# Kernel optimization log

Measured on AMD Instinct MI355X. Metric: run time of the kernel, lower is better.

The kernel has to match this reference:

```python
"""Hybrid bidirectional encoder block (Hymba-style parallel head groups).

One trunk layer, applied with shared weights to two request groups:
  x_prompt (BATCH, SEQ, D_MODEL), p_prompt (DEPTH, BATCH, SEQ, 256)
  x_sample (DEC_BATCH, DEC_SEQ, D_MODEL), p_sample (DEPTH, DEC_BATCH, DEC_SEQ, 256)
Returns (y_prompt (BATCH, SEQ, D_MODEL), y_sample (DEC_BATCH, DEC_SEQ, D_MODEL)).

Layer:
  n  = RMSNorm(h)
  one combined input projection -> columns split among
     group A: GQA (8 q heads, 2 kv heads), per-head RMS q/k norm, 2-D axial rotary,
              bidirectional, swept in 128-query blocks
     group B: 2-D neighbourhood attention (8 heads), min(8,ROWS) x 16 clamped window,
              key/value rows gathered per query grid row, learned 2-D relative bias
  per-group output RMSNorm, concat, one output projection, residual add
  gated MLP with centred depthwise conv (width 3) on the up-projection, residual add
  per-layer input embedding: h += sigmoid(RMSNorm(h) W_g) * (p[i] W_ple)
  final RMSNorm
"""
import math
import jax, jax.numpy as jnp
from jax import lax
import numpy as np

D_MODEL = 1024
BATCH = 32
SEQ = 2048
DEPTH = 1
DEC_BATCH = 4
DEC_SEQ = 4096

HEAD_DIM = 64
N_Q_A = 8
N_KV_A = 2
GROUP_A = N_Q_A // N_KV_A
N_HEADS_B = 8
WIDTH_A = N_Q_A * HEAD_DIM
WIDTH_B = N_HEADS_B * HEAD_DIM
MIX_WIDTH = WIDTH_A + WIDTH_B
KV_WIDTH_A = N_KV_A * HEAD_DIM
IN_PROJ_WIDTH = WIDTH_A + 2 * KV_WIDTH_A + 3 * WIDTH_B
Q_BLOCK = 128
GRID_W = 64
ROPE_AXIS_DIM = HEAD_DIM // 2
ROPE_THETA = 10000.0
NA_KH = 8
NA_KW = 16
D_FF = 2816
CONV_W = 3
PLE_DIM = 256
EPS = 1e-6


def _rmsnorm(x, g):
    x32 = x.astype(jnp.float32)
    y = x32 * lax.rsqrt(jnp.mean(x32 * x32, axis=-1, keepdims=True) + EPS)
    return (y * g.astype(jnp.float32)).astype(x.dtype)


def _rope_tables(seq):
    t = jnp.arange(seq)
    row = (t // GRID_W).astype(jnp.float32)
    col = (t % GRID_W).astype(jnp.float32)
    freqs = ROPE_THETA ** (-jnp.arange(0, ROPE_AXIS_DIM, 2, dtype=jnp.float32) / ROPE_AXIS_DIM)
    ang_r = row[:, None] * freqs[None]
    ang_c = col[:, None] * freqs[None]
    return jnp.cos(ang_r), jnp.sin(ang_r), jnp.cos(ang_c), jnp.sin(ang_c)


def _rotate(x, cos, sin):
    cos = cos[None, :, None, :].astype(x.dtype)
    sin = sin[None, :, None, :].astype(x.dtype)
    x1, x2 = jnp.split(x, 2, axis=-1)
    return jnp.concatenate([x1 * cos - x2 * sin, x2 * cos + x1 * sin], axis=-1)


def _axial_rope(x, tables):
    cos_r, sin_r, cos_c, sin_c = tables
    xr, xc = x[..., :ROPE_AXIS_DIM], x[..., ROPE_AXIS_DIM:]
    return jnp.concatenate([_rotate(xr, cos_r, sin_r), _rotate(xc, cos_c, sin_c)], axis=-1)


def _gqa_blocked(q, k, v):
    b, s, _, dh = q.shape
    nb = s // Q_BLOCK
    scale = 1.0 / math.sqrt(dh)
    qb = q.reshape(b, nb, Q_BLOCK, N_KV_A, GROUP_A, dh).transpose(1, 0, 2, 3, 4, 5)

    def block(qblk):
        sc = jnp.einsum('bqkgd,bskd->bkgqs', qblk, k, preferred_element_type=jnp.float32) * scale
        p = jax.nn.softmax(sc, axis=-1).astype(v.dtype)
        return jnp.einsum('bkgqs,bskd->bqkgd', p, v)

    o = lax.map(block, qb)
    return o.transpose(1, 0, 2, 3, 4, 5).reshape(b, s, WIDTH_A)


def _neighbourhood_attention(q, k, v, rpb):
    b, s, h, dh = q.shape
    rows = s // GRID_W
    kh = min(NA_KH, rows)
    scale = 1.0 / math.sqrt(dh)
    qg = q.reshape(b, rows, GRID_W, h, dh)
    kg = k.reshape(b, rows, GRID_W, h, dh)
    vg = v.reshape(b, rows, GRID_W, h, dh)
    r_idx = jnp.arange(rows)
    r_start = jnp.clip(r_idx - kh // 2, 0, rows - kh)
    c = jnp.arange(GRID_W)
    c_start = jnp.clip(c - NA_KW // 2, 0, GRID_W - NA_KW)
    kc = c
    col_ok = (kc[None, :] >= c_start[:, None]) & (kc[None, :] < c_start[:, None] + NA_KW)
    dc_idx = jnp.clip(kc[None, :] - c[:, None] + NA_KW - 1, 0, 2 * NA_KW - 2)
    rpb_c = rpb[:, :, dc_idx].astype(jnp.float32)

    def row_fn(args):
        r, r0, q_row = args
        k_strip = lax.dynamic_slice_in_dim(kg, r0, kh, axis=1)
        v_strip = lax.dynamic_slice_in_dim(vg, r0, kh, axis=1)
        dr_idx = r0 + jnp.arange(kh) - r + NA_KH - 1
        bias = rpb_c[:, dr_idx].transpose(0, 2, 1, 3)
        sc = jnp.einsum('bqhd,bikhd->bhqik', q_row, k_strip,
                        preferred_element_type=jnp.float32) * scale + bias[None]
        sc = jnp.where(col_ok[None, None, :, None, :], sc, -jnp.inf)
        p = jax.nn.softmax(sc.reshape(b, h, GRID_W, kh * GRID_W), axis=-1)
        p = p.reshape(b, h, GRID_W, kh, GRID_W).astype(v.dtype)
        return jnp.einsum('bhqik,bikhd->bqhd', p, v_strip)

    o = lax.map(row_fn, (r_idx, r_start, qg.transpose(1, 0, 2, 3, 4)))
    return o.transpose(1, 0, 2, 3, 4).reshape(b, s, WIDTH_B)


def _dwconv_centred(u, w, bias):
    up = jnp.pad(u, ((0, 0), (1, 1), (0, 0)))
    return up[:, :-2] * w[0] + up[:, 1:-1] * w[1] + up[:, 2:] * w[2] + bias


def _trunk(x, p, attn_norm, w_in, q_norm_a, k_norm_a, rpb_b, out_norm_a, out_norm_b,
           w_out, ffn_norm, w_up, conv_w, conv_b, w_down, ple_norm, w_ple_gate, w_ple,
           final_norm):
    b, s, _ = x.shape
    tables = _rope_tables(s)
    h = x
    for i in range(DEPTH):
        n = _rmsnorm(h, attn_norm[i])
        proj = n @ w_in[i]
        splits = np.cumsum([WIDTH_A, KV_WIDTH_A, KV_WIDTH_A, WIDTH_B, WIDTH_B])
        qa, ka, va, qb, kb, vb = jnp.split(proj, splits, axis=-1)
        qa = _rmsnorm(qa.reshape(b, s, N_Q_A, HEAD_DIM), q_norm_a[i])
        ka = _rmsnorm(ka.reshape(b, s, N_KV_A, HEAD_DIM), k_norm_a[i])
        va = va.reshape(b, s, N_KV_A, HEAD_DIM)
        qa = _axial_rope(qa, tables)
        ka = _axial_rope(ka, tables)
        out_a = _gqa_blocked(qa, ka, va)
        out_b = _neighbourhood_attention(qb.reshape(b, s, N_HEADS_B, HEAD_DIM),
                                         kb.reshape(b, s, N_HEADS_B, HEAD_DIM),
                                         vb.reshape(b, s, N_HEADS_B, HEAD_DIM), rpb_b[i])
        mixed = jnp.concatenate([_rmsnorm(out_a, out_norm_a[i]),
                                 _rmsnorm(out_b, out_norm_b[i])], axis=-1)
        h = h + mixed @ w_out[i]
        n2 = _rmsnorm(h, ffn_norm[i])
        u = _dwconv_centred(n2 @ w_up[i], conv_w[i], conv_b[i])
        a, g = jnp.split(u, 2, axis=-1)
        h = h + (a * jax.nn.gelu(g, approximate=True)) @ w_down[i]
        gate = jax.nn.sigmoid(_rmsnorm(h, ple_norm[i]) @ w_ple_gate[i])
        h = h + gate * (p[i] @ w_ple[i])
    return _rmsnorm(h, final_norm)


def setup_inputs(seed: int = 0) -> dict:
    key = jax.random.key(seed)
    ks = jax.random.split(key, 24)
    f32 = jnp.float32

    def nrm(k, shape, scale):
        return jax.random.normal(k, shape, f32) * scale

    def gain(k, shape):
        return 1.0 + 0.05 * jax.random.normal(k, shape, f32)

    return {
        "x_prompt": nrm(ks[0], (BATCH, SEQ, D_MODEL), 1.0),
        "x_sample": nrm(ks[1], (DEC_BATCH, DEC_SEQ, D_MODEL), 1.0),
        "p_prompt": nrm(ks[2], (DEPTH, BATCH, SEQ, PLE_DIM), 1.0),
        "p_sample": nrm(ks[3], (DEPTH, DEC_BATCH, DEC_SEQ, PLE_DIM), 1.0),
        "attn_norm": gain(ks[4], (DEPTH, D_MODEL)),
        "w_in": nrm(ks[5], (DEPTH, D_MODEL, IN_PROJ_WIDTH), D_MODEL ** -0.5),
        "q_norm_a": gain(ks[6], (DEPTH, HEAD_DIM)),
        "k_norm_a": gain(ks[7], (DEPTH, HEAD_DIM)),
        "rpb_b": nrm(ks[8], (DEPTH, N_HEADS_B, 2 * NA_KH - 1, 2 * NA_KW - 1), 0.1),
        "out_norm_a": gain(ks[9], (DEPTH, WIDTH_A)),
        "out_norm_b": gain(ks[10], (DEPTH, WIDTH_B)),
        "w_out": nrm(ks[11], (DEPTH, MIX_WIDTH, D_MODEL), MIX_WIDTH ** -0.5),
        "ffn_norm": gain(ks[12], (DEPTH, D_MODEL)),
        "w_up": nrm(ks[13], (DEPTH, D_MODEL, 2 * D_FF), D_MODEL ** -0.5),
        "conv_w": nrm(ks[14], (DEPTH, CONV_W, 2 * D_FF), CONV_W ** -0.5),
        "conv_b": nrm(ks[15], (DEPTH, 2 * D_FF), 0.02),
        "w_down": nrm(ks[16], (DEPTH, D_FF, D_MODEL), D_FF ** -0.5),
        "ple_norm": gain(ks[17], (DEPTH, D_MODEL)),
        "w_ple_gate": nrm(ks[18], (DEPTH, D_MODEL, D_MODEL), D_MODEL ** -0.5),
        "w_ple": nrm(ks[19], (DEPTH, PLE_DIM, D_MODEL), PLE_DIM ** -0.5),
        "final_norm": gain(ks[20], (D_MODEL,)),
    }


def reference(x_prompt, x_sample, p_prompt, p_sample, attn_norm, w_in, q_norm_a, k_norm_a,
              rpb_b, out_norm_a, out_norm_b, w_out, ffn_norm, w_up, conv_w, conv_b, w_down,
              ple_norm, w_ple_gate, w_ple, final_norm):
    y_prompt = _trunk(x_prompt, p_prompt, attn_norm, w_in, q_norm_a, k_norm_a, rpb_b,
                      out_norm_a, out_norm_b, w_out, ffn_norm, w_up, conv_w, conv_b, w_down,
                      ple_norm, w_ple_gate, w_ple, final_norm)
    y_sample = _trunk(x_sample, p_sample, attn_norm, w_in, q_norm_a, k_norm_a, rpb_b,
                      out_norm_a, out_norm_b, w_out, ffn_norm, w_up, conv_w, conv_b, w_down,
                      ple_norm, w_ple_gate, w_ple, final_norm)
    return (y_prompt, y_sample)
```

## Files before the change

### kernel.hip

```cpp
#include <hip/hip_cooperative_groups.h>
#include <hip/hip_runtime.h>
#include <cstdio>
#include <cstdint>
namespace pg8 {
#define PG8_LAS __attribute__((address_space(3)))
typedef unsigned short bf16_t;
typedef short bf16x8 __attribute__((ext_vector_type(8)));
typedef float f32x4 __attribute__((ext_vector_type(4)));
typedef unsigned u32x4 __attribute__((ext_vector_type(4)));
constexpr int BM = 256, BK = 64, HALF = 128, HTB = HALF * BK * 2  , STAGE_BYTES = 8 * HTB, NXCD = 8, WGM = 8;

__host__ __device__ __forceinline__ int lds_byte(int r, int c) { const int st = (r >> 4) * 2 + (c >> 5), rr = r & 15, cc = c & 31, ob = rr * 64 + cc * 2; return st * 1024 + (ob ^ (((ob >> 9) & 1) << 5)); }
__host__ __device__ __forceinline__ void stage_rc(int b, int& R, int& C) { const int st = b / 1024, sb = b % 1024, swz = sb ^ (((sb >> 9) & 1) << 5); R = (st >> 1) * 16 + swz / 64; C = (st & 1) * 32 + (swz % 64) / 2; }
__host__ __device__ __forceinline__ int perm32(int rho) { const int n = rho >> 4, i = rho & 15; return 8 * (i >> 2) + 4 * n + (i & 3); }

struct Unit { int pm, pn; };
struct Gemm { const bf16_t* A; const bf16_t* Bt; int M, N, K; size_t a_tstep; };

struct StaticOrder {
    int nM, nN, nwg, G, c;
    __host__ __device__ void init(int M, int N, int G_, int c_) { nM = M / BM; nN = N / BM; nwg = nM * nN; G = G_; c = c_; }
    __host__ __device__ bool next(int i, Unit& u) const {
        const long L = (long)i * G + c; if (L >= nwg) return false;
        int wgid = (int)L; { const int q = nwg / NXCD, r = nwg % NXCD, xcd = wgid % NXCD, off = wgid / NXCD; wgid = (xcd < r ? xcd * (q + 1) : r * (q + 1) + (xcd - r) * q) + off; }
// ... 155 lines not shown
        if (wid < 4) { const int cc = lane * 4, bj = cc >> 7, c = cc & 127;
            const float* src = (wid < 3 ? cw + (size_t)wid * 2 * dff : cb) + bj * dff + u.pn * HALF + c;
            __builtin_amdgcn_global_load_lds((const unsigned*)src, (PG8_LAS unsigned*)(lds + STAGE_BYTES + PF_W_OFF + par * 4096 + wid * 1024), 16, 0, 0);
        } else { const int g = u.pm * 254 - 1 + (wid - 4) * 64 + lane; const int gc = g < 0 ? 0 : (g >= Mrows ? Mrows - 1 : g);
            __builtin_amdgcn_global_load_lds((const unsigned*)(ssq + gc), (PG8_LAS unsigned*)(lds + STAGE_BYTES + PF_S_OFF + par * 1024 + (wid - 4) * 256), 4, 0, 0); }
    }
    template <bool MASKED> __device__ __forceinline__ void conv(const f32x4 (&acc)[2][2][4][2], const PG8_LAS float* Wl, const PG8_LAS float* X, int wr, int rbase, int gbase, int col, int cbase) const {
#pragma unroll
        for (int n = 0; n < 2; ++n) {
            f32x4 w[2][4];
#pragma unroll
            for (int bj = 0; bj < 2; ++bj)
#pragma unroll
                for (int k = 0; k < 4; ++k) w[bj][k] = *(const PG8_LAS f32x4*)(Wl + k * 256 + bj * HALF + col + 4 * n);
#pragma unroll
            for (int ai = 0; ai < 2; ++ai) { const int sg = 2 * ai + wr; const int slotP = (sg > 0) ? (sg - 1) * 2 + 1 : 8, slotN = (sg < 3) ? (sg + 1) * 2 : 8;
                f32x4 saved[2], haloN[2];
#pragma unroll
                for (int bj = 0; bj < 2; ++bj) { saved[bj] = *(const PG8_LAS f32x4*)(X + slotP * 256 + bj * HALF + col + 4 * n); haloN[bj] = *(const PG8_LAS f32x4*)(X + slotN * 256 + bj * HALF + col + 4 * n); }
#pragma unroll
                for (int m = 0; m < 4; ++m) { const int r = rbase + ai * HALF + m * 16, g = gbase + r;
                    f32x2 hp = (f32x2){1.f, 1.f}, hn = hp;
                    if constexpr (MASKED) { const int S = (g < 65536) ? 2048 : 4096; const int t = g & (S - 1); const float a = (t != 0) ? 1.f : 0.f, b = (t != S - 1) ? 1.f : 0.f; hp = (f32x2){a, a}; hn = (f32x2){b, b}; }
                    f32x2 y[2][2];
#pragma unroll
                    for (int bj = 0; bj < 2; ++bj) { const f32x4 cur = acc[ai][bj][m][n]; const f32x4 nx = (m < 3) ? acc[ai][bj][m < 3 ? m + 1 : 3][n] : haloN[bj];
#pragma unroll
                        for (int h2 = 0; h2 < 2; ++h2) { const int i0 = 2 * h2, i1 = 2 * h2 + 1;
                            f32x2 pin, nin;
                            pin.x = PG8_DPPF(PG8_DPPF(0.f, saved[bj][i0], 0x121, true), cur[i0], 0x111, false); pin.y = PG8_DPPF(PG8_DPPF(0.f, saved[bj][i1], 0x121, true), cur[i1], 0x111, false);
                            nin.x = PG8_DPPF(PG8_DPPF(0.f, nx[i0], 0x12f, true), cur[i0], 0x101, false);        nin.y = PG8_DPPF(PG8_DPPF(0.f, nx[i1], 0x12f, true), cur[i1], 0x101, false);
                            if constexpr (MASKED) { pin *= hp; nin *= hn; }
                            const f32x2 c2 = (f32x2){cur[i0], cur[i1]}, w0 = (f32x2){w[bj][0][i0], w[bj][0][i1]}, w1 = (f32x2){w[bj][1][i0], w[bj][1][i1]}, w2 = (f32x2){w[bj][2][i0], w[bj][2][i1]}, bb = (f32x2){w[bj][3][i0], w[bj][3][i1]};
                            y[bj][h2] = __builtin_elementwise_fma(w2, nin, __builtin_elementwise_fma(w0, pin, __builtin_elementwise_fma(w1, c2, bb))); }
                        saved[bj] = cur; }
                    u32x2 pk;
#pragma unroll
                    for (int h2 = 0; h2 < 2; ++h2) { const f32x2 a = y[0][h2], gg = y[1][h2];
                        const f32x2 g2 = gg * gg, u3 = __builtin_elementwise_fma(g2 * gg, (f32x2){0.044715f, 0.044715f}, gg), z = u3 * -2.302208198f;
                        f32x2 d; d.x = __builtin_amdgcn_exp2f(z.x); d.y = __builtin_amdgcn_exp2f(z.y); d = d + 1.0f;
                        f32x2 rc; rc.x = __builtin_amdgcn_rcpf(d.x); rc.y = __builtin_amdgcn_rcpf(d.y);
                        const f32x2 o = (a * gg) * rc;
                        pk[h2] = cvt_pk_bf16(o.x, o.y); }
                    if (r >= 1 && r <= 254 && g < Mrows) *(u32x2*)(ACT + (size_t)g * dff + cbase + 4 * n) = pk;
                    __builtin_amdgcn_sched_barrier(0); } } }
    }
    __device__ __forceinline__ void full(f32x4 (&acc)[2][2][4][2], const Unit& u, int wr_, int wc_, int fr_, int fq_, PG8_LAS unsigned char* lds, int tid_, int ui) const {
        int tid = tid_; asm volatile("" : "+v"(tid));
        const int wid = __builtin_amdgcn_readfirstlane(tid >> 6), lane = tid & 63, wr = wid >> 2, wc = wid & 3, fr = lane & 15, fq = lane >> 4; (void)wr_; (void)wc_; (void)fr_; (void)fq_;
        const int gbase = u.pm * 254 - 1, rbase = wr * 64 + fr, col = wc * 32 + 8 * fq, cbase = u.pn * HALF + col;
        const unsigned voff = (unsigned)cbase * 4u;
        const int par = ui & 1;
        const PG8_LAS float* Wl = (const PG8_LAS float*)(lds + STAGE_BYTES + PF_W_OFF + par * 4096);
        const PG8_LAS float* Sl = (const PG8_LAS float*)(lds + STAGE_BYTES + PF_S_OFF + par * 1024);
        PG8_LAS float* X = (PG8_LAS float*)(lds + STAGE_BYTES);
#pragma unroll
        for (int ai = 0; ai < 2; ++ai)
#pragma unroll
            for (int m = 0; m < 4; ++m) {
                const float rs = __builtin_amdgcn_rsqf(Sl[rbase + ai * HALF + m * 16] * (1.0f / 1024.0f) + RMS_EPS);
#pragma unroll
                for (int bj = 0; bj < 2; ++bj)
#pragma unroll
                    for (int n = 0; n < 2; ++n) { acc[ai][bj][m][n] *= rs; asm volatile("" : "+v"(acc[ai][bj][m][n])); }
                __builtin_amdgcn_sched_barrier(0); }
        if (tid < 64) *(PG8_LAS f32x4*)(X + 8 * 256 + tid * 4) = (f32x4){0.f, 0.f, 0.f, 0.f};
        if (fr == 0) {
#pragma unroll
            for (int ai = 0; ai < 2; ++ai)
#pragma unroll
                for (int bj = 0; bj < 2; ++bj)
#pragma unroll
                    for (int n = 0; n < 2; ++n) *(PG8_LAS f32x4*)(X + ((2 * ai + wr) * 2 + 0) * 256 + bj * HALF + col + 4 * n) = acc[ai][bj][0][n]; }
        if (fr == 15) {
#pragma unroll
            for (int ai = 0; ai < 2; ++ai)
#pragma unroll
                for (int bj = 0; bj < 2; ++bj)
#pragma unroll
                    for (int n = 0; n < 2; ++n) *(PG8_LAS f32x4*)(X + ((2 * ai + wr) * 2 + 1) * 256 + bj * HALF + col + 4 * n) = acc[ai][bj][3][n]; }
        asm volatile("s_waitcnt lgkmcnt(0)" ::: "memory"); __builtin_amdgcn_s_barrier(); asm volatile("" ::: "memory");
        const bool boundary = ((gbase + 256) >> 11) != (gbase >> 11);
        (void)boundary; conv<true>(acc, Wl, X, wr, rbase, gbase, col, cbase);
    }
};

template <class Epi, class Sched, bool ALIGN_EPI = false, bool SP2 = false>
__device__ __forceinline__ void gemm_phase(PG8_LAS unsigned char* lds, const Gemm g, const Sched& S, const Epi& E) {
    int tid = threadIdx.x; asm volatile("" : "+v"(tid));
    const int wid = __builtin_amdgcn_readfirstlane(tid >> 6), lane = tid & 63, wr = wid >> 2, wc = wid & 3, fr = lane & 15, fq = lane >> 4;
    const int K = g.K, nt = K / BK;
    unsigned voffA[2], voffB[2];
#pragma unroll
    for (int i = 0; i < 2; ++i) { int R, C; stage_rc(tid * 16 + i * 8192, R, C); const int Rb = Epi::PERM ? ((R & ~31) + perm32(R & 31)) : R;
        voffA[i] = (unsigned)(R * K + C) * 2u; voffB[i] = (unsigned)(Rb * K + C) * 2u; }
    const size_t kstep = (size_t)(BK * 2);
    const size_t hstep = (size_t)HALF * K * 2;
    const size_t tstep = 2 * hstep;
    const size_t tstepA = g.a_tstep ? g.a_tstep : tstep;
    const unsigned ldsw = (unsigned)wid * 1024u;
    const int aoff = lds_byte(wr * 64 + fr, fq * 8), boff = lds_byte(wc * 32 + fr, fq * 8);
#define PG8_SA(b, h) (((b) * 2 + (h)) * HTB)
#define PG8_SB(b, h) ((4 + (b) * 2 + (h)) * HTB)
#define PG8_STAGE(bufoff, gbase, voff) do { _Pragma("unroll") for (int _i = 0; _i < 2; ++_i) \
        __builtin_amdgcn_global_load_lds((const unsigned*)((const char*)(gbase) + (voff)[_i]), (PG8_LAS unsigned*)(lds + (bufoff) + ldsw + _i * 8192), 16, 0, 0); } while (0)
#define PG8_LDA(dst, b, h) do { _Pragma("unroll") for (int m = 0; m < 4; ++m) _Pragma("unroll") for (int k = 0; k < 2; ++k) dst[m][k] = *(const PG8_LAS bf16x8*)(lds + PG8_SA(b, h) + aoff + m * 2048 + k * 1024); } while (0)
#define PG8_LDB(dst, b, h) do { _Pragma("unroll") for (int n = 0; n < 2; ++n) _Pragma("unroll") for (int k = 0; k < 2; ++k) dst[n][k] = *(const PG8_LAS bf16x8*)(lds + PG8_SB(b, h) + boff + n * 2048 + k * 1024); } while (0)
#define PG8_MMA(ai, bj, At, Bt) do { __builtin_amdgcn_s_setprio(1); _Pragma("unroll") for (int m = 0; m < 4; ++m) _Pragma("unroll") for (int n = 0; n < 2; ++n) _Pragma("unroll") for (int k = 0; k < 2; ++k) \
        acc[ai][bj][m][n] = __builtin_amdgcn_mfma_f32_16x16x32_bf16(Bt[n][k], At[m][k], acc[ai][bj][m][n], 0, 0, 0); __builtin_amdgcn_s_setprio(0); } while (0)
#define PG8_WAIT_V(n) asm volatile("s_waitcnt vmcnt(" #n ")" ::: "memory")
#define PG8_WAIT_L(n) asm volatile("s_waitcnt lgkmcnt(" #n ")" ::: "memory")
#define PG8_BAR __builtin_amdgcn_s_barrier()
#define PG8_SCHED __builtin_amdgcn_sched_barrier(0)
    Unit cur, nxt; int ui = 0;
    if (!S.next(0, cur)) return;
    f32x4 acc[2][2][4][2];
#pragma unroll
    for (int a = 0; a < 2; ++a)
#pragma unroll
        for (int b = 0; b < 2; ++b)
#pragma unroll
            for (int m = 0; m < 4; ++m)
#pragma unroll
                for (int n = 0; n < 2; ++n) acc[a][b][m][n] = (f32x4){0.f, 0.f, 0.f, 0.f};
    bf16x8 At[4][2], B0[2][2], B1[2][2];
    const char* cA = (const char*)g.A + (size_t)cur.pm * tstepA; const char* cB = (const char*)g.Bt + (size_t)cur.pn * tstep;
    S.a_ready(cur);
    if constexpr (Epi::FULL) E.prefetch(lds, tid, cur, 0);
    if constexpr (Epi::MIDSCALE) E.prep(lds, tid, cur, wr, fr);
    if constexpr (SP2) {
        PG8_STAGE(PG8_SB(0, 0), cB, voffB); PG8_STAGE(PG8_SB(0, 1), cB + hstep, voffB); PG8_STAGE(PG8_SA(0, 0), cA, voffA); PG8_STAGE(PG8_SA(0, 1), cA + hstep, voffA);
        if (wr == 1) PG8_BAR;
        PG8_WAIT_V(2); PG8_BAR;
        PG8_STAGE(PG8_SB(1, 0), cB + kstep, voffB); PG8_STAGE(PG8_SA(1, 0), cA + kstep, voffA); PG8_STAGE(PG8_SB(1, 1), cB + hstep + kstep, voffB);
        PG8_WAIT_V(6); PG8_BAR;
    } else {
        PG8_STAGE(PG8_SB(0, 0), cB, voffB); PG8_STAGE(PG8_SA(0, 0), cA, voffA); PG8_STAGE(PG8_SB(0, 1), cB + hstep, voffB); PG8_STAGE(PG8_SA(0, 1), cA + hstep, voffA);
        if (wr == 1) PG8_BAR;
        PG8_WAIT_V(4); PG8_BAR;
        PG8_STAGE(PG8_SB(1, 0), cB + kstep, voffB); PG8_STAGE(PG8_SA(1, 0), cA + kstep, voffA); PG8_STAGE(PG8_SB(1, 1), cB + hstep + kstep, voffB);
        PG8_WAIT_V(6); PG8_BAR;
    }
    for (;;) {
        const bool has_next = S.next(ui + 1, nxt);
        const char* nA = has_next ? (const char*)g.A + (size_t)nxt.pm * tstepA : cA; const char* nB = has_next ? (const char*)g.Bt + (size_t)nxt.pn * tstep : cB;
        for (int t = 0; t < nt; t += 2) {
            if constexpr (Epi::MIDSCALE) { if (t == (nt >> 1)) E.midscale(acc, lds, tid); }
            const bool last = (t == nt - 2);
            const char* a1 = cA + (size_t)(t + 1) * kstep;
            const char* a2 = last ? nA : cA + (size_t)(t + 2) * kstep; const char* b2 = last ? nB : cB + (size_t)(t + 2) * kstep;
            const char* a3 = a2 + kstep; const char* b3 = b2 + kstep;
            if (last && has_next) S.a_ready(nxt);
            if constexpr (SP2) {
            PG8_LDB(B0, 0, 0); PG8_LDB(B1, 0, 1); PG8_SCHED; PG8_LDA(At, 0, 0); PG8_STAGE(PG8_SA(1, 1), a1 + hstep, voffA);
            PG8_WAIT_V(8); PG8_WAIT_L(0); PG8_BAR; PG8_MMA(0, 0, At, B0); PG8_MMA(0, 1, At, B1); PG8_BAR; PG8_SCHED;
            PG8_LDA(At, 0, 1); PG8_STAGE(PG8_SB(0, 0), b2, voffB); PG8_STAGE(PG8_SB(0, 1), b2 + hstep, voffB); PG8_STAGE(PG8_SA(0, 0), a2, voffA);
            PG8_WAIT_V(8); PG8_WAIT_L(0); PG8_BAR; PG8_MMA(1, 0, At, B0); PG8_MMA(1, 1, At, B1); PG8_BAR; PG8_SCHED;
            PG8_LDB(B0, 1, 0); PG8_LDB(B1, 1, 1); PG8_SCHED; PG8_LDA(At, 1, 0); PG8_STAGE(PG8_SA(0, 1), a2 + hstep, voffA);
            PG8_WAIT_V(8); PG8_WAIT_L(0); PG8_BAR; PG8_MMA(0, 0, At, B0); PG8_MMA(0, 1, At, B1); PG8_BAR; PG8_SCHED;
            PG8_LDA(At, 1, 1); PG8_STAGE(PG8_SB(1, 0), b3, voffB); PG8_STAGE(PG8_SB(1, 1), b3 + hstep, voffB); PG8_STAGE(PG8_SA(1, 0), a3, voffA);
            PG8_WAIT_V(8); PG8_WAIT_L(0); PG8_BAR; PG8_MMA(1, 0, At, B0); PG8_MMA(1, 1, At, B1); PG8_BAR; PG8_SCHED;
            } else {
            PG8_LDB(B0, 0, 0); PG8_SCHED; PG8_LDA(At, 0, 0); PG8_STAGE(PG8_SA(1, 1), a1 + hstep, voffA);
            PG8_WAIT_L(8); PG8_BAR; PG8_WAIT_L(0); PG8_MMA(0, 0, At, B0); PG8_BAR; PG8_SCHED;
            PG8_LDB(B1, 0, 1); PG8_STAGE(PG8_SB(0, 0), b2, voffB);
            PG8_BAR; PG8_WAIT_L(0); PG8_MMA(0, 1, At, B1); PG8_BAR;
// ... 499 lines not shown
            xb_add(&bar[XB_XGEN(b.x)], 1u);
            asm volatile("s_waitcnt vmcnt(0)" ::: "memory");
        } else {
            XB_SPIN(xb_ld(&bar[XB_XGEN(b.x)]) == gen, bar);
            __builtin_amdgcn_fence(__ATOMIC_ACQUIRE, "agent");
            asm volatile("s_waitcnt vmcnt(0)" ::: "memory");
        }
    }
    __syncthreads();
}

typedef const __attribute__((address_space(4))) unsigned char* kptr_t;
struct Args { const float* in[21]; float* out; unsigned char* ws; };

__global__ void __launch_bounds__(NWAVES * 64, 2) hymba_fwd(Args args) {
    extern __shared__ __attribute__((aligned(16))) unsigned char lds[];
    cg::grid_group grid = cg::this_grid();
    LAS unsigned char* const L = (LAS unsigned char*)lds;
    const int wave = __builtin_amdgcn_readfirstlane(threadIdx.x >> 6);
    const int G = gridDim.x, bx = blockIdx.x, vcu = (G % 8 == 0) ? (bx % 8) * (G / 8) + bx / 8 : bx;
    const int gw = vcu * NWAVES + wave, NGW = G * NWAVES;
    if (threadIdx.x < 2) ((volatile LAS unsigned*)(L + XB_ST_OFF))[threadIdx.x] = 0u;
    __syncthreads();
    { kptr_t kp0 = (kptr_t)__builtin_amdgcn_kernarg_segment_ptr(); unsigned char* const ws0 = (unsigned char*)(*(const __attribute__((address_space(4))) unsigned long long*)(kp0 + 8 * 22));
      (void)xcd_barrier_post((unsigned*)(ws0 + WS_BAR), (volatile LAS unsigned*)(L + XB_ST_OFF)); }
#define SEAM_BAR() do { kptr_t kpb = (kptr_t)__builtin_amdgcn_kernarg_segment_ptr(); asm volatile("" : "+s"(kpb)); XcdBarrier xb_; xb_.bar = (unsigned*)((unsigned char*)(*(const __attribute__((address_space(4))) unsigned long long*)(kpb + 8 * 22)) + WS_BAR); \
        xb_.x = xb_xcc_id(); xb_.st = (volatile LAS unsigned*)(L + XB_ST_OFF); xcd_barrier(xb_); } while (0)
#define PHASE_PTRS() int tid = threadIdx.x; asm volatile("" : "+v"(tid)); const int lane = tid & 63; (void)lane; kptr_t kp = (kptr_t)__builtin_amdgcn_kernarg_segment_ptr(); asm volatile("" : "+s"(kp)); unsigned char* const ws = (unsigned char*)KLD(22); float* const out = (float*)KLD(21); (void)out; \
    float* const ssq2 = (float*)(ws + WS_SSQ2); float* const ssq3 = (float*)(ws + WS_SSQ3); float* const ssq4 = (float*)(ws + WS_SSQ4); float* const ssqA = (float*)(ws + WS_SSQA); float* const ssqB = (float*)(ws + WS_SSQB); (void)ssqA; (void)ssqB; float* const rope = (float*)(ws + WS_ROPE); (void)ssq2; (void)ssq3; (void)ssq4; (void)rope; \
    bf16* const PROJ = (bf16*)(ws + WS_PROJ); bf16* const XNO = (bf16*)(ws + WS_XNO); (void)PROJ; (void)XNO;
#define KLD(i) (*(const __attribute__((address_space(4))) unsigned long long*)(kp + 8 * (i)))
#define KIN(i) ((const float*)KLD(i))

    {
        PHASE_PTRS();
        const float* const x_prompt = KIN(0); const float* const x_sample = KIN(1); const float* const p_prompt = KIN(2); const float* const p_sample = KIN(3);
        bf16* const Win_t = (bf16*)(ws + WS_WIN); bf16* const Wout_t = (bf16*)(ws + WS_WOUT); bf16* const Wup_t = (bf16*)(ws + WS_WUP); bf16* const Wdown_t = (bf16*)(ws + WS_WDOWN);
        bf16* const Wgate_t = (bf16*)(ws + WS_WGATE); bf16* const Wple_t = (bf16*)(ws + WS_WPLE); bf16* const PB = (bf16*)(ws + WS_PB);
        LAS float* scr = (LAS float*)(L + wave * 16384);
        constexpr int I_IN = (DM / 64) * (NPROJ / 32), I_OUT = (DM / 64) * (DM / 32), I_UP = (DM / 64) * (NUP / 32), I_DOWN = (DFF / 64) * (DM / 32), I_GATE = I_OUT, I_PLE = (PLE / 64) * (DM / 32);
        constexpr int NITEMS = I_IN + I_OUT + I_UP + I_DOWN + I_GATE + I_PLE;
        for (int it = gw; it < NITEMS; it += NGW) {
            int r = it;
            if (r < I_IN) { p0_transpose_item(KIN(5), DM, NPROJ, Win_t, scr, r, lane, nullptr, nullptr, 0, na_body::COL_QB, na_body::COL_KB, C2); continue; } r -= I_IN;
            if (r < I_OUT) { p0_transpose_item(KIN(11), DM, DM, Wout_t, scr, r, lane, KIN(9), KIN(10), 512, 0, 0, 1.f); continue; } r -= I_OUT;
            if (r < I_UP) { p0_transpose_item(KIN(13), DM, NUP, Wup_t, scr, r, lane, KIN(12), nullptr, 1 << 30, 0, 0, 1.f, true); continue; } r -= I_UP;
            if (r < I_DOWN) { p0_transpose_item(KIN(16), DFF, DM, Wdown_t, scr, r, lane, nullptr, nullptr, 0, 0, 0, 1.f); continue; } r -= I_DOWN;
            if (r < I_GATE) { p0_transpose_item(KIN(18), DM, DM, Wgate_t, scr, r, lane, KIN(17), nullptr, 1 << 30, 0, 0, 1.f); continue; } r -= I_GATE;
            p0_transpose_item(KIN(19), PLE, DM, Wple_t, scr, r, lane, nullptr, nullptr, 0, 0, 0, 1.f);
        }
        const float* gain = KIN(4);
        for (int m0 = gw; m0 < M_ALL; m0 += 2 * NGW) {
            const int m1 = m0 + NGW; const bool has1 = m1 < M_ALL; const int m1c = has1 ? m1 : m0;
            const float* xrow0 = (m0 < M_PROMPT) ? x_prompt + (size_t)m0 * DM : x_sample + (size_t)(m0 - M_PROMPT) * DM;
            const float* xrow1 = (m1c < M_PROMPT) ? x_prompt + (size_t)m1c * DM : x_sample + (size_t)(m1c - M_PROMPT) * DM;
            const float* prow0 = (m0 < M_PROMPT) ? p_prompt + (size_t)m0 * PLE : p_sample + (size_t)(m0 - M_PROMPT) * PLE;
            const float* prow1 = (m1c < M_PROMPT) ? p_prompt + (size_t)m1c * PLE : p_sample + (size_t)(m1c - M_PROMPT) * PLE;
            const f32x4* xr0 = (const f32x4*)xrow0 + lane; const f32x4* xr1 = (const f32x4*)xrow1 + lane;
            f32x4 v0[4], v1[4]; float s0 = 0.f, s1 = 0.f;
#pragma unroll
            for (int j = 0; j < 4; ++j) { v0[j] = xr0[64 * j]; v1[j] = xr1[64 * j]; }
            const f32x4 pv0 = ((const f32x4*)prow0)[lane], pv1 = ((const f32x4*)prow1)[lane];
#pragma unroll
            for (int j = 0; j < 4; ++j) { s0 += (v0[j].x * v0[j].x + v0[j].y * v0[j].y) + (v0[j].z * v0[j].z + v0[j].w * v0[j].w); s1 += (v1[j].x * v1[j].x + v1[j].y * v1[j].y) + (v1[j].z * v1[j].z + v1[j].w * v1[j].w); }
            const float rs0 = __builtin_amdgcn_rsqf(wave_sum(s0) * (1.f / DM) + 1e-6f), rs1 = __builtin_amdgcn_rsqf(wave_sum(s1) * (1.f / DM) + 1e-6f);
            unsigned long long* o80 = (unsigned long long*)(XNO + (size_t)m0 * DM) + lane; unsigned long long* o81 = (unsigned long long*)(XNO + (size_t)m1c * DM) + lane;
#pragma unroll
            for (int j = 0; j < 4; ++j) { const f32x4 g = ((const f32x4*)gain)[lane + 64 * j];
                o80[64 * j] = (unsigned long long)pk2(v0[j].x * rs0 * g.x, v0[j].y * rs0 * g.y) | ((unsigned long long)pk2(v0[j].z * rs0 * g.z, v0[j].w * rs0 * g.w) << 32);
                if (has1) o81[64 * j] = (unsigned long long)pk2(v1[j].x * rs1 * g.x, v1[j].y * rs1 * g.y) | ((unsigned long long)pk2(v1[j].z * rs1 * g.z, v1[j].w * rs1 * g.w) << 32); }
            ((unsigned long long*)(PB + (size_t)m0 * PLE))[lane] = (unsigned long long)pk2(pv0.x, pv0.y) | ((unsigned long long)pk2(pv0.z, pv0.w) << 32);
            if (has1) ((unsigned long long*)(PB + (size_t)m1 * PLE))[lane] = (unsigned long long)pk2(pv1.x, pv1.y) | ((unsigned long long)pk2(pv1.z, pv1.w) << 32);
        }
        for (int e = bx * (NWAVES * 64) + tid; e < M_ALL; e += G * NWAVES * 64) { ssq2[e] = 0.f; ssq3[e] = 0.f; ssq4[e] = 0.f; ssqA[e] = 0.f; ssqB[e] = 0.f; }
        for (int e = bx * (NWAVES * 64) + tid; e < 1024; e += G * NWAVES * 64) { const int pos = e >> 4, i = e & 15;
            const float freq = exp2f(-(float)i * (13.287712379549449f / 16.0f)); float s, c; sincos_cw((float)pos * freq, s, c); rope[e] = c; rope[1024 + e] = s; }
    }
    if (G > (1 << 24)) grid.sync();
    SEAM_BAR();

    {
        PHASE_PTRS(); bf16* const Win_t = (bf16*)(ws + WS_WIN);
        pg8::Gemm g{XNO, Win_t, M_ALL, NPROJ, DM}; pg8::StaticOrder S; S.init(M_ALL, NPROJ, G, bx);
        pg8::EpiBf16Rs E{PROJ, NPROJ, nullptr};
        pg8::gemm_phase<pg8::EpiBf16Rs, pg8::StaticOrder, true, true>(L, g, S, E);
#ifdef PROBE_P1X2
        pg8::gemm_phase<pg8::EpiBf16Rs, pg8::StaticOrder, true, true>(L, g, S, E);
#endif
    }
    {
        PHASE_PTRS(); bf16* const PB = (bf16*)(ws + WS_PB); bf16* const Wple_t = (bf16*)(ws + WS_WPLE); bf16* const EB = (bf16*)(ws + WS_E);
        pg8::Gemm g{PB, Wple_t, M_ALL, DM, PLE}; pg8::StaticOrder S; S.init(M_ALL, DM, G, bx);
        pg8::EpiBf16Rs E{EB, DM, nullptr};
        pg8::gemm_phase<pg8::EpiBf16Rs, pg8::StaticOrder, true, true>(L, g, S, E);
    }
    SEAM_BAR();

    {
        PHASE_PTRS();
        const float* qn = KIN(6); const float* kn = KIN(7);
        const int a = lane & 7;
        const long NIT = (long)M_ALL * 10 / 8;
        for (long it = gw; it < NIT; it += NGW) {
            const long item = it * 8 + (lane >> 3); const int m = (int)(item / 10), j = (int)(item % 10);
            const int t = (m < M_PROMPT) ? (m & (S_PROMPT - 1)) : (m & (S_SAMPLE - 1));
            bf16* p = PROJ + (size_t)m * NPROJ + j * 64 + a * 8;
            const v4u raw = *(const v4u*)p;
            float v[8] = {bflo(raw.x), bfhi(raw.x), bflo(raw.y), bfhi(raw.y), bflo(raw.z), bfhi(raw.z), bflo(raw.w), bfhi(raw.w)};
            float ss = 0.f;
#pragma unroll
            for (int i = 0; i < 8; ++i) ss += v[i] * v[i];
            ss += __shfl_xor(ss, 1); ss += __shfl_xor(ss, 2); ss += __shfl_xor(ss, 4);
            const float rs = __builtin_amdgcn_rsqf(ss * (1.f / 64.f) + 1e-6f);
            const float* gn = (j < 8 ? qn : kn) + a * 8;
            const int pos = (a < 4) ? (t >> 6) : (t & 63);
            const float* ct = rope + pos * 16 + (a & 1) * 8;
            const float sc = (j < 8) ? C2 : 1.0f;
            float o[8];
#pragma unroll
            for (int i = 0; i < 8; ++i) { const float y = v[i] * rs * gn[i]; const float py = __shfl_xor(y, 2); const float cs = ct[i], sn = ct[1024 + i];
                o[i] = ((a & 2) == 0 ? y * cs - py * sn : y * cs + py * sn) * sc; }
            v4u w; w.x = pk2(o[0], o[1]); w.y = pk2(o[2], o[3]); w.z = pk2(o[4], o[5]); w.w = pk2(o[6], o[7]);
            *(v4u*)p = w;
        }
    }
    SEAM_BAR();

    {
        PHASE_PTRS();
        const attn_body::bf16* Q = (const attn_body::bf16*)PROJ; const attn_body::bf16* K = Q + 512; const attn_body::bf16* V = Q + 640; attn_body::bf16* Ob = (attn_body::bf16*)XNO;
        for (int pair = vcu; pair < 256; pair += G) { const int b = pair >> 3, h = pair & 7;
            for (int qb = 0; qb < 8; ++qb) attn_body::attn_unit<8>((long)b * S_PROMPT, S_PROMPT / 64, h, h >> 2, qb, Q, K, V, Ob, ssqA, (char*)lds); }
        for (int su = vcu; su < 256; su += G) { const int pair = su >> 3, b = pair >> 3, h = pair & 7;
            for (int k = 0; k < 2; ++k) attn_body::attn_unit<8>((long)M_PROMPT + (long)b * S_SAMPLE, S_SAMPLE / 64, h, h >> 2, (su & 7) * 2 + k, Q, K, V, Ob, ssqA, (char*)lds); }
        __syncthreads();
        LAS float* Tb = (LAS float*)(L + NA_T_OFF + wave * NA_T_BYTES);
        LAS float* wsf = (LAS float*)(L + NA_WSF_OFF + wave * 256);
        for (int e = lane; e < na_body::T_FLOATS; e += 64) Tb[e] = 0.f;
        { const float* rpb = KIN(8) + wave * 15 * 31;
          for (int e = lane; e < 15 * 31; e += 64) { const int dr = e / 31, dc = e % 31; Tb[na_body::T_GUARD + dr * 32 + dc] = rpb[e] * LOG2E; } }
        LAS unsigned char* wl = L + wave * na_body::TILE_BYTES;
        const unsigned wl_addr = (unsigned)(uintptr_t)(lds + wave * na_body::TILE_BYTES);
#ifdef PROBE_NAX2
        for (int rep_ = 0; rep_ < 2; ++rep_)
#endif
        for (int bu = vcu; bu < 1280; bu += G) {
            int rowbase, rows, r;
            if (bu < 1024) { rowbase = (bu >> 5) * S_PROMPT; rows = 32; r = bu & 31; } else { const int s = bu - 1024; rowbase = M_PROMPT + (s >> 6) * S_SAMPLE; rows = 64; r = s & 63; }
#ifdef PROBE_NAX2
            na_body::na_unit(ws, (unsigned)WS_PROJ, (unsigned)WS_XNO, rep_ ? (unsigned)(800 * MiB) : (unsigned)WS_SSQB, rowbase, rows, r, wave, wl, wl_addr, Tb + na_body::T_GUARD, wsf);
#else
            na_body::na_unit(ws, (unsigned)WS_PROJ, (unsigned)WS_XNO, (unsigned)WS_SSQB, rowbase, rows, r, wave, wl, wl_addr, Tb + na_body::T_GUARD, wsf);
#endif
        }
    }
    SEAM_BAR();

    {
        PHASE_PTRS(); bf16* const Wout_t = (bf16*)(ws + WS_WOUT); bf16* const H1B = (bf16*)(ws + WS_H1B); const float* const x_prompt = KIN(0); const float* const x_sample = KIN(1);
        pg8::Gemm g{XNO, Wout_t, M_ALL, DM, DM}; pg8::StaticOrder S; S.init(M_ALL, DM, G, bx);
        pg8::EpiOutProj E{x_prompt, x_sample, M_PROMPT, H1B, ssq2, ssqA, ssqB};
        pg8::gemm_phase<pg8::EpiOutProj, pg8::StaticOrder, true, true>(L, g, S, E);
    }
    SEAM_BAR();

    {
        PHASE_PTRS(); bf16* const Wup_t = (bf16*)(ws + WS_WUP); bf16* const H1B = (bf16*)(ws + WS_H1B); bf16* const ACT = (bf16*)(ws + WS_ACT);
        constexpr int NM_UP = (M_ALL + 253) / 254;
        pg8::Gemm g{H1B - DM, Wup_t, NM_UP * 256, NUP, DM, (size_t)254 * DM * 2}; pg8::StaticOrder S; S.init(NM_UP * 256, NUP, G, bx);
        pg8::EpiConvGate E{ACT, ssq2, KIN(14), KIN(15), M_ALL, DFF};
        pg8::gemm_phase<pg8::EpiConvGate, pg8::StaticOrder, true, true>(L, g, S, E);
#ifdef PROBE_P5X2
        pg8::gemm_phase<pg8::EpiConvGate, pg8::StaticOrder, true, true>(L, g, S, E);
#endif
    }
    SEAM_BAR();

    {
        PHASE_PTRS(); bf16* const ACT = (bf16*)(ws + WS_ACT); bf16* const Wdown_t = (bf16*)(ws + WS_WDOWN); bf16* const H2B = (bf16*)(ws + WS_H2B); bf16* const H1B = (bf16*)(ws + WS_H1B);
        pg8::Gemm g{ACT, Wdown_t, M_ALL, DM, DFF}; pg8::StaticOrder S; S.init(M_ALL, DM, G, bx);
        pg8::EpiResB E{H1B, H2B, ssq3};
        pg8::gemm_phase<pg8::EpiResB, pg8::StaticOrder, true, true>(L, g, S, E);
    }
    SEAM_BAR();

    {
        PHASE_PTRS(); bf16* const H2B = (bf16*)(ws + WS_H2B); bf16* const Wgate_t = (bf16*)(ws + WS_WGATE); bf16* const EB = (bf16*)(ws + WS_E); bf16* const H3B = (bf16*)(ws + WS_H3B);
        pg8::Gemm g{H2B, Wgate_t, M_ALL, DM, DM}; pg8::StaticOrder S; S.init(M_ALL, DM, G, bx);
        pg8::EpiGate E{H2B, EB, H3B, ssq3, ssq4};
        pg8::gemm_phase<pg8::EpiGate, pg8::StaticOrder, true, true>(L, g, S, E);
    }
    SEAM_BAR();

    {
        PHASE_PTRS();
        const f32x4* fg = (const f32x4*)KIN(20) + lane;
        const f32x4 g0 = fg[0], g1 = fg[64], g2 = fg[128], g3 = fg[192];
        const bf16* const H3B = (const bf16*)(ws + WS_H3B);
        for (int m0 = gw; m0 < M_ALL; m0 += 2 * NGW) {
            const int m1 = m0 + NGW; const bool has1 = m1 < M_ALL; const int m1c = has1 ? m1 : m0;
            const v2u* hr0 = (const v2u*)(H3B + (size_t)m0 * DM) + lane; const v2u* hr1 = (const v2u*)(H3B + (size_t)m1c * DM) + lane;
            v2u a[4], b[4];
#pragma unroll
            for (int j = 0; j < 4; ++j) { a[j] = hr0[64 * j]; b[j] = hr1[64 * j]; }
            const float rs0 = __builtin_amdgcn_rsqf(ssq4[m0] * (1.f / DM) + 1e-6f), rs1 = __builtin_amdgcn_rsqf(ssq4[m1c] * (1.f / DM) + 1e-6f);
            f32x4* xr0 = (f32x4*)(out + (size_t)m0 * DM) + lane; f32x4* xr1 = (f32x4*)(out + (size_t)m1c * DM) + lane;
            const f32x4 gg[4] = {g0, g1, g2, g3};
// ... 27 lines not shown
```

Before: 3.233 ms.

## Fuse q/k RMS norm and axial rotary into input projection GEMM epilogue

```diff
diff --git a/kernel.hip b/kernel.hip
--- a/kernel.hip
+++ b/kernel.hip
@@ -261,6 +261,63 @@
         asm volatile("s_waitcnt lgkmcnt(0)" ::: "memory"); __builtin_amdgcn_s_barrier(); asm volatile("" ::: "memory");
         const bool boundary = ((gbase + 256) >> 11) != (gbase >> 11);
         (void)boundary; conv<true>(acc, Wl, X, wr, rbase, gbase, col, cbase);
+    }
+};
+
+__device__ __forceinline__ float xsum16_(float x) { auto rr = __builtin_amdgcn_permlane16_swap(__float_as_uint(x), __float_as_uint(x), false, false); return __uint_as_float(rr[0]) + __uint_as_float(rr[1]); }
+__device__ __forceinline__ float xsum32_(float x) { auto rr = __builtin_amdgcn_permlane32_swap(__float_as_uint(x), __float_as_uint(x), false, false); return __uint_as_float(rr[0]) + __uint_as_float(rr[1]); }
+__device__ __forceinline__ float xlane32_(float x, bool lo) { auto rr = __builtin_amdgcn_permlane32_swap(__float_as_uint(x), __float_as_uint(x), false, false); return __uint_as_float(lo ? rr[1] : rr[0]); }
+struct EpiProj {
+    static constexpr bool PERM = true, AFTER_DRAIN = false, MIDSCALE = false, FULL = true;
+    bf16_t* O; int ldc; const float* qn; const float* kn; const float* rope; float qscale;
+    __device__ __forceinline__ void prefetch(PG8_LAS unsigned char*, int, const Unit&, int) const {}
+    __device__ __forceinline__ void full(f32x4 (&acc)[2][2][4][2], const Unit& u, int wr_, int wc_, int fr_, int fq_, PG8_LAS unsigned char* lds, int tid_, int) const {
+        int tid = tid_; asm volatile("" : "+v"(tid));
+        const int wid = __builtin_amdgcn_readfirstlane(tid >> 6), lane = tid & 63, wr = wid >> 2, wc = wid & 3, fr = lane & 15, fq = lane >> 4; (void)wr_; (void)wc_; (void)fr_; (void)fq_;
+        const int rbase = wr * 64 + fr, col = wc * 32 + 8 * fq;
+        bf16_t* const obase = O + (size_t)(u.pm * BM + rbase) * ldc + u.pn * BM + col;
+        if (u.pn > 2) {
+#pragma unroll
+            for (int ai = 0; ai < 2; ++ai)
+#pragma unroll
+                for (int m = 0; m < 4; ++m)
+#pragma unroll
+                    for (int bj = 0; bj < 2; ++bj) *(u32x4*)(obase + (size_t)(ai * HALF + m * 16) * ldc + bj * HALF) = pack8(acc[ai][bj][m][0], acc[ai][bj][m][1]);
+            return;
+        }
+        PG8_LAS float* Xs = (PG8_LAS float*)(lds + STAGE_BYTES);
+        float ssl[2][4][2];
+#pragma unroll
+        for (int ai = 0; ai < 2; ++ai)
+#pragma unroll
+            for (int m = 0; m < 4; ++m)
+#pragma unroll
+                for (int bj = 0; bj < 2; ++bj) { float s = sumsq8(acc[ai][bj][m][0], acc[ai][bj][m][1]); s = xsum16_(s); s = xsum32_(s); ssl[ai][m][bj] = s;
+                    if (fq == 0) Xs[((ai * HALF + rbase + m * 16) * 2 + bj) * 4 + wc] = s; }
+        asm volatile("s_waitcnt lgkmcnt(0)" ::: "memory"); __builtin_amdgcn_s_barrier(); asm volatile("" ::: "memory");
+        const bool isq = u.pn < 2, lo = fq < 2;
+        const float* gp = (isq ? qn : kn) + 32 * (wc & 1) + 8 * fq;
+        const f32x4 g0 = *(const f32x4*)gp, g1 = *(const f32x4*)(gp + 4);
+        const float sc = isq ? qscale : 1.0f;
+#pragma unroll
+        for (int ai = 0; ai < 2; ++ai)
+#pragma unroll
+            for (int m = 0; m < 4; ++m) { const int r = ai * HALF + rbase + m * 16, grow = u.pm * BM + r;
+                const int t = (grow < 65536) ? (grow & 2047) : (grow & 4095); const int pos = (wc & 1) ? (t & 63) : (t >> 6);
+                const float* ct = rope + pos * 16 + 8 * (fq & 1);
+                const f32x4 c0 = *(const f32x4*)ct, c1 = *(const f32x4*)(ct + 4), s0 = *(const f32x4*)(ct + 1024), s1 = *(const f32x4*)(ct + 1028);
+#pragma unroll
+                for (int bj = 0; bj < 2; ++bj) { f32x4 v0 = acc[ai][bj][m][0], v1 = acc[ai][bj][m][1];
+                    if (isq || bj == 0) {
+                        const float tot = ssl[ai][m][bj] + Xs[(r * 2 + bj) * 4 + (wc ^ 1)];
+                        const float rs = __builtin_amdgcn_rsqf(tot * (1.0f / 64.0f) + RMS_EPS) * sc;
+                        const f32x4 y0 = v0 * rs * g0, y1 = v1 * rs * g1; f32x4 p0, p1;
+#pragma unroll
+                        for (int i = 0; i < 4; ++i) { p0[i] = xlane32_(y0[i], lo); p1[i] = xlane32_(y1[i], lo); }
+                        const f32x4 sg0 = lo ? -s0 : s0, sg1 = lo ? -s1 : s1;
+                        v0 = y0 * c0 + p0 * sg0; v1 = y1 * c1 + p1 * sg1; }
+                    *(u32x4*)(obase + (size_t)(ai * HALF + m * 16) * ldc + bj * HALF) = pack8(v0, v1); }
+                __builtin_amdgcn_sched_barrier(0); }
     }
 };
 
@@ -926,47 +983,14 @@
     {
         PHASE_PTRS(); bf16* const Win_t = (bf16*)(ws + WS_WIN);
         pg8::Gemm g{XNO, Win_t, M_ALL, NPROJ, DM}; pg8::StaticOrder S; S.init(M_ALL, NPROJ, G, bx);
-        pg8::EpiBf16Rs E{PROJ, NPROJ, nullptr};
-        pg8::gemm_phase<pg8::EpiBf16Rs, pg8::StaticOrder, true, true>(L, g, S, E);
-#ifdef PROBE_P1X2
-        pg8::gemm_phase<pg8::EpiBf16Rs, pg8::StaticOrder, true, true>(L, g, S, E);
-#endif
+        pg8::EpiProj E{PROJ, NPROJ, KIN(6), KIN(7), rope, C2};
+        pg8::gemm_phase<pg8::EpiProj, pg8::StaticOrder, true, true>(L, g, S, E);
     }
     {
         PHASE_PTRS(); bf16* const PB = (bf16*)(ws + WS_PB); bf16* const Wple_t = (bf16*)(ws + WS_WPLE); bf16* const EB = (bf16*)(ws + WS_E);
         pg8::Gemm g{PB, Wple_t, M_ALL, DM, PLE}; pg8::StaticOrder S; S.init(M_ALL, DM, G, bx);
         pg8::EpiBf16Rs E{EB, DM, nullptr};
         pg8::gemm_phase<pg8::EpiBf16Rs, pg8::StaticOrder, true, true>(L, g, S, E);
-    }
-    SEAM_BAR();
-
-    {
-        PHASE_PTRS();
-        const float* qn = KIN(6); const float* kn = KIN(7);
-        const int a = lane & 7;
-        const long NIT = (long)M_ALL * 10 / 8;
-        for (long it = gw; it < NIT; it += NGW) {
-            const long item = it * 8 + (lane >> 3); const int m = (int)(item / 10), j = (int)(item % 10);
-            const int t = (m < M_PROMPT) ? (m & (S_PROMPT - 1)) : (m & (S_SAMPLE - 1));
-            bf16* p = PROJ + (size_t)m * NPROJ + j * 64 + a * 8;
-            const v4u raw = *(const v4u*)p;
-            float v[8] = {bflo(raw.x), bfhi(raw.x), bflo(raw.y), bfhi(raw.y), bflo(raw.z), bfhi(raw.z), bflo(raw.w), bfhi(raw.w)};
-            float ss = 0.f;
-#pragma unroll
-            for (int i = 0; i < 8; ++i) ss += v[i] * v[i];
-            ss += __shfl_xor(ss, 1); ss += __shfl_xor(ss, 2); ss += __shfl_xor(ss, 4);
-            const float rs = __builtin_amdgcn_rsqf(ss * (1.f / 64.f) + 1e-6f);
-            const float* gn = (j < 8 ? qn : kn) + a * 8;
-            const int pos = (a < 4) ? (t >> 6) : (t & 63);
-            const float* ct = rope + pos * 16 + (a & 1) * 8;
-            const float sc = (j < 8) ? C2 : 1.0f;
-            float o[8];
-#pragma unroll
-            for (int i = 0; i < 8; ++i) { const float y = v[i] * rs * gn[i]; const float py = __shfl_xor(y, 2); const float cs = ct[i], sn = ct[1024 + i];
-                o[i] = ((a & 2) == 0 ? y * cs - py * sn : y * cs + py * sn) * sc; }
-            v4u w; w.x = pk2(o[0], o[1]); w.y = pk2(o[2], o[3]); w.z = pk2(o[4], o[5]); w.w = pk2(o[6], o[7]);
-            *(v4u*)p = w;
-        }
     }
     SEAM_BAR();
 
```

Result: no change. 3.190 ms (-1.3%).
